# Optimization experiments

Measured on AMD Instinct MI355X. Metric: run time of the kernel, lower is better.

Reference implementation:

```python
"""One inference step (prompt group + sample group) of a hybrid gated-parallel decoder trunk.

Per layer (post-norm, DeepNorm residual scaling, adaLN conditioning on c):
  x <- LN1(alpha*x + 0.5*g1*SwiGLU_1(x*(1+s1)+b1))            (macaron half-step FFN)
  u  = x*(1+s2)+b2
  x <- LN2(alpha*x + g2*W_out(sig(gA)*P_A(RG-LRU branch) + sig(gB)*P_B(chunk-gMLP branch)))
  x <- LN3(alpha*x + 0.5*g3*SwiGLU_2(x*(1+s3)+b3))            (macaron half-step FFN)
The two token mixers read the same modulated input u through ONE combined input projection
whose columns are split into [rnn_x | rnn_gate | gmlp_u | gmlp_v | gate_A | gate_B].

Inputs:
  x_prompt   (BATCH, SEQ, D_MODEL)          positions 0..SEQ-1
  x_sample   (DEC_BATCH, DEC_SEQ, D_MODEL)  positions PAST_LEN..PAST_LEN+DEC_SEQ-1
  state_conv (DEPTH, DEC_BATCH, CONV_W-1, D_RNN)  last 3 conv-input rows of the RG-LRU branch
  state_h    (DEPTH, DEC_BATCH, D_RNN)            RG-LRU hidden state after PAST_LEN tokens
  c_prompt   (BATCH, D_MODEL), c_sample (DEC_BATCH, D_MODEL)  conditioning vectors
  weights (leading DEPTH axis).
Outputs (tuple):
  y_prompt        (BATCH, SEQ, D_MODEL)
  y_sample        (DEC_BATCH, DEC_SEQ, D_MODEL)
  new_conv_prompt (DEPTH, BATCH, CONV_W-1, D_RNN)
  new_h_prompt    (DEPTH, BATCH, D_RNN)
  new_conv_sample (DEPTH, DEC_BATCH, CONV_W-1, D_RNN)
  new_h_sample    (DEPTH, DEC_BATCH, D_RNN)
  new_v_sample    (DEPTH, DEC_BATCH, DEC_SEQ, D_GMLP)  normalised v rows of the new chunk
"""
import jax, jax.numpy as jnp
from jax import lax

D_MODEL = 2048
BATCH = 4
SEQ = 2048
DEPTH = 1
DEC_BATCH = 128
DEC_SEQ = 4

D_RNN = D_MODEL // 2
RNN_BLOCKS = 16
RNN_BW = D_RNN // RNN_BLOCKS
CONV_W = 4
LRU_C = 8.0
D_GMLP = D_MODEL // 2
CHUNK = 128
GMLP_GROUPS = 8
GMLP_GW = D_GMLP // GMLP_GROUPS
D_FF = 5632
ALPHA = (2.0 * DEPTH) ** 0.25
BETA = (8.0 * DEPTH) ** -0.25
LN_EPS = 1e-5
N_MOD = 9
IN_COLS = 2 * D_RNN + 2 * D_GMLP + 2 * D_MODEL


def layer_norm(x, g, b):
    xf = x.astype(jnp.float32)
    mu = jnp.mean(xf, axis=-1, keepdims=True)
    var = jnp.mean(jnp.square(xf - mu), axis=-1, keepdims=True)
    y = (xf - mu) * lax.rsqrt(var + LN_EPS)
    return (y * g.astype(jnp.float32) + b.astype(jnp.float32)).astype(x.dtype)


def swiglu(u, w_gu, w_down):
    gv = u @ w_gu
    g, v = jnp.split(gv, 2, axis=-1)
    return (jax.nn.silu(g) * v) @ w_down


def causal_conv(xpad, w, b):
    T = xpad.shape[1] - CONV_W + 1
    out = b
    for k in range(CONV_W):
        out = out + xpad[:, k:k + T] * w[k]
    return out


def rg_lru(x, h0, wa, ba, wx, bx, lam, reset_first):
    B, T, _ = x.shape
    f32 = jnp.float32
    xf = x.astype(f32)
    xb = xf.reshape(B, T, RNN_BLOCKS, RNN_BW)
    r = jax.nn.sigmoid(jnp.einsum('btnd,nde->btne', xb, wa.astype(f32)).reshape(B, T, D_RNN) + ba.astype(f32))
    i = jax.nn.sigmoid(jnp.einsum('btnd,nde->btne', xb, wx.astype(f32)).reshape(B, T, D_RNN) + bx.astype(f32))
    log_a = -LRU_C * r * jax.nn.softplus(-lam.astype(f32))
    a = jnp.exp(log_a)
    mult = jnp.sqrt(-jnp.expm1(2.0 * log_a))
    if reset_first:
        mult = jnp.where((jnp.arange(T) == 0)[None, :, None], 1.0, mult)
    bt = mult * i * xf

    def step(h, ab):
        a_t, b_t = ab
        h = a_t * h + b_t
        return h, h

    hT, ys = lax.scan(step, h0.astype(f32), (jnp.swapaxes(a, 0, 1), jnp.swapaxes(bt, 0, 1)))
    return jnp.swapaxes(ys, 0, 1), hT


def chunk_spatial_mix(v, w_s, b_s):
    B, T, _ = v.shape
    n = min(T, CHUNK)
    mask = jnp.tril(jnp.ones((n, n), dtype=bool))
    w = jnp.where(mask[None], w_s[:, :n, :n], 0.0)
    vb = v.reshape(B, T // n, n, GMLP_GROUPS, GMLP_GW)
    s = jnp.einsum('gts,bcsgd->bctgd', w, vb) + jnp.transpose(b_s[:, :n])[None, None, :, :, None]
    return s.reshape(B, T, D_GMLP)


def token_mixing(u, conv_buf, h0, reset_first, p):
    proj = u @ p['w_in']
    o1 = D_RNN
    o2 = o1 + D_RNN
    o3 = o2 + D_GMLP
    o4 = o3 + D_GMLP
    o5 = o4 + D_MODEL
    xr, gr, gu, gv, ga, gb = (proj[..., :o1], proj[..., o1:o2], proj[..., o2:o3],
                              proj[..., o3:o4], proj[..., o4:o5], proj[..., o5:])
    xpad = jnp.concatenate([conv_buf.astype(xr.dtype), xr], axis=1)
    new_buf = xpad[:, -(CONV_W - 1):]
    xc = causal_conv(xpad, p['conv_w'], p['conv_b'])
    y_lru, hT = rg_lru(xc, h0, p['lru_wa'], p['lru_ba'], p['lru_wx'], p['lru_bx'], p['lru_lambda'], reset_first)
    y_a = (y_lru.astype(u.dtype) * jax.nn.gelu(gr)) @ p['w_pa']
    vn = layer_norm(gv, p['gmlp_ln_g'], p['gmlp_ln_b'])
    s = chunk_spatial_mix(vn, p['gmlp_ws'], p['gmlp_bs'])
    y_b = (gu * s) @ p['w_pb']
    m = jax.nn.sigmoid(ga) * y_a + jax.nn.sigmoid(gb) * y_b
    return m @ p['w_out'], new_buf, hT.astype(u.dtype), vn


def decoder_layer(x, c, conv_buf, h0, reset_first, p):
    mod = jax.nn.silu(c) @ p['w_ada'] + p['b_ada']
    mod = mod.reshape(c.shape[0], 1, N_MOD, D_MODEL)
    sh1, sc1, g1, sh2, sc2, g2, sh3, sc3, g3 = [mod[:, :, k] for k in range(N_MOD)]
    ln_g, ln_b = p['ln_g'], p['ln_b']
    u = x * (1.0 + sc1) + sh1
    x = layer_norm(ALPHA * x + 0.5 * g1 * swiglu(u, p['ffn1_w_gu'], p['ffn1_w_down']), ln_g[0], ln_b[0])
    u = x * (1.0 + sc2) + sh2
    mix, new_buf, hT, vn = token_mixing(u, conv_buf, h0, reset_first, p)
    x = layer_norm(ALPHA * x + g2 * mix, ln_g[1], ln_b[1])
    u = x * (1.0 + sc3) + sh3
    x = layer_norm(ALPHA * x + 0.5 * g3 * swiglu(u, p['ffn2_w_gu'], p['ffn2_w_down']), ln_g[2], ln_b[2])
    return x, new_buf, hT, vn


def setup_inputs(seed: int = 0) -> dict:
    key = jax.random.key(seed)
    ks = jax.random.split(key, 32)
    f32 = jnp.float32
    L = DEPTH

    def nrm(k, shape, scale):
        return jax.random.normal(k, shape, f32) * scale

    a8 = jax.random.uniform(ks[20], (L, D_RNN), f32, 0.9, 0.999)
    a = a8 ** (1.0 / LRU_C)
    lam = jnp.log(a) - jnp.log1p(-a)
    return {
        'x_prompt': nrm(ks[0], (BATCH, SEQ, D_MODEL), 1.0),
        'x_sample': nrm(ks[1], (DEC_BATCH, DEC_SEQ, D_MODEL), 1.0),
        'state_conv': nrm(ks[2], (L, DEC_BATCH, CONV_W - 1, D_RNN), 1.0),
        'state_h': nrm(ks[3], (L, DEC_BATCH, D_RNN), 0.5),
        'c_prompt': nrm(ks[4], (BATCH, D_MODEL), 1.0),
        'c_sample': nrm(ks[5], (DEC_BATCH, D_MODEL), 1.0),
        'w_ada': nrm(ks[6], (L, D_MODEL, N_MOD * D_MODEL), 0.5 * D_MODEL ** -0.5),
        'b_ada': nrm(ks[7], (L, N_MOD * D_MODEL), 0.02),
        'ffn1_w_gu': nrm(ks[8], (L, D_MODEL, 2 * D_FF), D_MODEL ** -0.5),
        'ffn1_w_down': nrm(ks[9], (L, D_FF, D_MODEL), BETA * D_FF ** -0.5),
        'ffn2_w_gu': nrm(ks[10], (L, D_MODEL, 2 * D_FF), D_MODEL ** -0.5),
        'ffn2_w_down': nrm(ks[11], (L, D_FF, D_MODEL), BETA * D_FF ** -0.5),
        'w_in': nrm(ks[12], (L, D_MODEL, IN_COLS), D_MODEL ** -0.5),
        'conv_w': nrm(ks[13], (L, CONV_W, D_RNN), CONV_W ** -0.5),
        'conv_b': nrm(ks[14], (L, D_RNN), 0.02),
        'lru_wa': nrm(ks[15], (L, RNN_BLOCKS, RNN_BW, RNN_BW), RNN_BW ** -0.5),
        'lru_ba': nrm(ks[16], (L, D_RNN), 0.02),
        'lru_wx': nrm(ks[17], (L, RNN_BLOCKS, RNN_BW, RNN_BW), RNN_BW ** -0.5),
        'lru_bx': nrm(ks[18], (L, D_RNN), 0.02),
        'lru_lambda': lam,
        'gmlp_ln_g': 1.0 + nrm(ks[21], (L, D_GMLP), 0.02),
        'gmlp_ln_b': nrm(ks[22], (L, D_GMLP), 0.02),
        'gmlp_ws': nrm(ks[23], (L, GMLP_GROUPS, CHUNK, CHUNK), CHUNK ** -0.5),
        'gmlp_bs': 1.0 + nrm(ks[24], (L, GMLP_GROUPS, CHUNK), 0.1),
        'w_pa': nrm(ks[25], (L, D_RNN, D_MODEL), D_RNN ** -0.5),
        'w_pb': nrm(ks[26], (L, D_GMLP, D_MODEL), D_GMLP ** -0.5),
        'w_out': nrm(ks[27], (L, D_MODEL, D_MODEL), BETA * D_MODEL ** -0.5),
        'ln_g': 1.0 + nrm(ks[28], (L, 3, D_MODEL), 0.02),
        'ln_b': nrm(ks[29], (L, 3, D_MODEL), 0.02),
    }


def reference(x_prompt, x_sample, state_conv, state_h, c_prompt, c_sample,
              w_ada, b_ada, ffn1_w_gu, ffn1_w_down, ffn2_w_gu, ffn2_w_down,
              w_in, conv_w, conv_b, lru_wa, lru_ba, lru_wx, lru_bx, lru_lambda,
              gmlp_ln_g, gmlp_ln_b, gmlp_ws, gmlp_bs, w_pa, w_pb, w_out, ln_g, ln_b):
    yp, ys = x_prompt, x_sample
    bp = x_prompt.shape[0]
    conv_p, h_p, conv_s, h_s, v_s = [], [], [], [], []
    for l in range(DEPTH):
        p = {
            'w_ada': w_ada[l], 'b_ada': b_ada[l],
            'ffn1_w_gu': ffn1_w_gu[l], 'ffn1_w_down': ffn1_w_down[l],
            'ffn2_w_gu': ffn2_w_gu[l], 'ffn2_w_down': ffn2_w_down[l],
            'w_in': w_in[l], 'conv_w': conv_w[l], 'conv_b': conv_b[l],
            'lru_wa': lru_wa[l], 'lru_ba': lru_ba[l], 'lru_wx': lru_wx[l], 'lru_bx': lru_bx[l],
            'lru_lambda': lru_lambda[l],
            'gmlp_ln_g': gmlp_ln_g[l], 'gmlp_ln_b': gmlp_ln_b[l],
            'gmlp_ws': gmlp_ws[l], 'gmlp_bs': gmlp_bs[l],
            'w_pa': w_pa[l], 'w_pb': w_pb[l], 'w_out': w_out[l],
            'ln_g': ln_g[l], 'ln_b': ln_b[l],
        }
        zero_buf = jnp.zeros((bp, CONV_W - 1, D_RNN), x_prompt.dtype)
        zero_h = jnp.zeros((bp, D_RNN), jnp.float32)
        yp, cbp, hbp, _ = decoder_layer(yp, c_prompt, zero_buf, zero_h, True, p)
        ys, cbs, hbs, vns = decoder_layer(ys, c_sample, state_conv[l], state_h[l], False, p)
        conv_p.append(cbp)
        h_p.append(hbp)
        conv_s.append(cbs)
        h_s.append(hbs)
        v_s.append(vns)
    return (yp, ys, jnp.stack(conv_p), jnp.stack(h_p), jnp.stack(conv_s), jnp.stack(h_s), jnp.stack(v_s))
```

## Files before the change

### kernel.hip

```cpp
#include <hip/hip_runtime.h>
#include <hip/hip_cooperative_groups.h>
#include <cstdio>
#include <cstdint>
namespace cg = cooperative_groups;

#define REPEAT_PH -1
#ifndef ONE_LAUNCH
#define ONE_LAUNCH 1
#endif

#define LAS __attribute__((address_space(3)))
typedef unsigned short bf16_t;
typedef short bf16x8 __attribute__((ext_vector_type(8)));
typedef float f32x4 __attribute__((ext_vector_type(4)));
typedef float f32x2 __attribute__((ext_vector_type(2)));
typedef unsigned u32x4 __attribute__((ext_vector_type(4)));
typedef unsigned u32x2 __attribute__((ext_vector_type(2)));

constexpr int DM = 2048, NP = 8192, NS = 512, MR = NP + NS, DFF = 5632, DR = 1024, INC = 8192, NMOD = 9 * DM;
constexpr int SEQ = 2048, NSEG = 32, SEGL = 64;
constexpr float ALPHA = 1.189207115002721f;
constexpr float LN_EPS = 1e-5f;
constexpr int NWAVES = 8;

// ... 42 lines not shown
            int wgid = (int)L; { const int q = nwg / NXCD, r = nwg % NXCD, xcd = wgid % NXCD, off = wgid / NXCD; wgid = (xcd < r ? xcd * (q + 1) : r * (q + 1) + (xcd - r) * q) + off; }
            const int nig = WGM * nN, gid = wgid / nig, fm = gid * WGM, gsz = (nM - fm) < WGM ? (nM - fm) : WGM;
            u.pm = fm + ((wgid % nig) % gsz); u.pn = (wgid % nig) / gsz; u.nt = nt; u.ks = -1;
            u.a = A + (size_t)u.pm * tA; u.b = Bt + (size_t)u.pn * tB; return true; }
        L -= nwg; const int per = s_nM * nN;
        if (L >= (long)per * s_splits) return false;
        const int ks = (int)L / per, rem = (int)L % per;
        u.pm = s_pm0 + rem % s_nM; u.pn = rem / s_nM; u.nt = s_nt; u.ks = ks;
        u.a = A + (size_t)u.pm * tA + (size_t)ks * s_nt * (BK * 2); u.b = Bt + (size_t)u.pn * tB + (size_t)ks * s_nt * (BK * 2); return true;
    }
};

__device__ __forceinline__ unsigned cvt_pk_bf16(float lo, float hi) { unsigned r; asm volatile("v_cvt_pk_bf16_f32 %0, %1, %2" : "=v"(r) : "v"(lo), "v"(hi)); return r; }

struct EpiF32 {
    static constexpr bool PERM = false, HAS_MID = false;
    float* C; int ldc; const float* bias;
    __device__ __forceinline__ void mid(f32x4 (&acc)[2][2][4][2], const Unit& u, int wr, int wc, int fr, int fq) const {}
    __device__ __forceinline__ void operator()(const f32x4 (&acc)[2][2][4][2], const Unit& u, int wr, int wc, int fr, int fq) const {
        const int row0 = u.pm * BM + wr * 64 + fr, col0 = u.pn * BM + wc * 32 + 4 * fq;
        f32x4 bv[2][2];
#pragma unroll
        for (int bj = 0; bj < 2; ++bj)
#pragma unroll
            for (int n = 0; n < 2; ++n) bv[bj][n] = *(const f32x4*)(bias + col0 + bj * HALF + n * 16);
#pragma unroll
        for (int ai = 0; ai < 2; ++ai)
#pragma unroll
            for (int m = 0; m < 4; ++m) { float* rowp = C + (size_t)(row0 + ai * HALF + m * 16) * ldc + col0;
#pragma unroll
                for (int bj = 0; bj < 2; ++bj)
#pragma unroll
                    for (int n = 0; n < 2; ++n) *(f32x4*)(rowp + bj * HALF + n * 16) = acc[ai][bj][m][n] + bv[bj][n]; }
    }
};
struct EpiBf16 {
    static constexpr bool PERM = true, HAS_MID = false;
    bf16_t* O; int ldc; f32x2* STP;
    __device__ __forceinline__ void mid(f32x4 (&acc)[2][2][4][2], const Unit& u, int wr, int wc, int fr, int fq) const {}
    __device__ __forceinline__ void operator()(const f32x4 (&acc)[2][2][4][2], const Unit& u, int wr, int wc, int fr, int fq) const {
        const int row0 = u.pm * BM + wr * 64 + fr, col0 = u.pn * BM + wc * 32 + 8 * fq;
#pragma unroll
        for (int ai = 0; ai < 2; ++ai)
#pragma unroll
            for (int m = 0; m < 4; ++m) { bf16_t* rowp = O + (size_t)(row0 + ai * HALF + m * 16) * ldc + col0;
#pragma unroll
                for (int bj = 0; bj < 2; ++bj) { const f32x4 v0 = acc[ai][bj][m][0], v1 = acc[ai][bj][m][1];
                    u32x4 w; w.x = cvt_pk_bf16(v0[0], v0[1]); w.y = cvt_pk_bf16(v0[2], v0[3]); w.z = cvt_pk_bf16(v1[0], v1[1]); w.w = cvt_pk_bf16(v1[2], v1[3]);
                    *(u32x4*)(rowp + bj * HALF) = w; } }
        if (u.pn >= 12 && u.pn < 16) {
#pragma unroll
            for (int ai = 0; ai < 2; ++ai)
#pragma unroll
                for (int m = 0; m < 4; ++m) { float s = 0.f, q = 0.f;
#pragma unroll
                    for (int bj = 0; bj < 2; ++bj)
#pragma unroll
                        for (int n = 0; n < 2; ++n) { const f32x4 v = acc[ai][bj][m][n]; s += (v[0] + v[1]) + (v[2] + v[3]); q += (v[0] * v[0] + v[1] * v[1]) + (v[2] * v[2] + v[3] * v[3]); }
                    s += __shfl_xor(s, 16); q += __shfl_xor(q, 16); s += __shfl_xor(s, 32); q += __shfl_xor(q, 32);
                    if (fq == 0) STP[(size_t)(row0 + ai * HALF + m * 16) * 16 + (u.pn - 12) * 4 + wc] = (f32x2){s, q}; } }
    }
};
struct EpiSwiglu {
    static constexpr bool PERM = true, HAS_MID = false;
    bf16_t* H;
    __device__ __forceinline__ void mid(f32x4 (&acc)[2][2][4][2], const Unit& u, int wr, int wc, int fr, int fq) const {}
    __device__ __forceinline__ void operator()(const f32x4 (&acc)[2][2][4][2], const Unit& u, int wr, int wc, int fr, int fq) const {
        const int row0 = u.pm * BM + wr * 64 + fr, col0 = u.pn * HALF + wc * 32 + 8 * fq;
#pragma unroll
        for (int ai = 0; ai < 2; ++ai)
#pragma unroll
            for (int m = 0; m < 4; ++m) { bf16_t* rowp = H + (size_t)(row0 + ai * HALF + m * 16) * DFF + col0;
                float o[8];
#pragma unroll
                for (int n = 0; n < 2; ++n)
#pragma unroll
                    for (int j = 0; j < 4; ++j) { const float g = acc[ai][0][m][n][j], v = acc[ai][1][m][n][j]; o[n * 4 + j] = g * sigmoid_fast(g) * v; }
                u32x4 w; w.x = cvt_pk_bf16(o[0], o[1]); w.y = cvt_pk_bf16(o[2], o[3]); w.z = cvt_pk_bf16(o[4], o[5]); w.w = cvt_pk_bf16(o[6], o[7]);
                *(u32x4*)rowp = w; }
    }
};
struct EpiResid {
    static constexpr bool PERM = false, HAS_MID = false;
    const float* xp; const float* xs; float* X; const float* MOD; int gk; float coef; float* PART;
    __device__ __forceinline__ void mid(f32x4 (&acc)[2][2][4][2], const Unit& u, int wr, int wc, int fr, int fq) const {}
    __device__ __forceinline__ void operator()(const f32x4 (&acc)[2][2][4][2], const Unit& u, int wr, int wc, int fr, int fq) const {
        const int row0 = u.pm * BM + wr * 64 + fr, col0 = u.pn * BM + wc * 32 + 4 * fq;
        if (u.ks >= 0) {
#pragma unroll
            for (int ai = 0; ai < 2; ++ai)
#pragma unroll
                for (int m = 0; m < 4; ++m) { float* orow = PART + ((size_t)u.ks * NS + (row0 + ai * HALF + m * 16 - NP)) * DM + col0;
#pragma unroll
                    for (int bj = 0; bj < 2; ++bj)
#pragma unroll
                        for (int n = 0; n < 2; ++n) *(f32x4*)(orow + bj * HALF + n * 16) = acc[ai][bj][m][n]; }
            return; }
        const bool samp = u.pm >= NP / BM;
        f32x4 gv[2][2];
        if (!samp) { const float* md = MOD + (size_t)(u.pm >> 3) * NMOD + gk * DM + col0;
#pragma unroll
            for (int bj = 0; bj < 2; ++bj)
#pragma unroll
                for (int n = 0; n < 2; ++n) gv[bj][n] = *(const f32x4*)(md + bj * HALF + n * 16) * coef; }
#pragma unroll
        for (int ai = 0; ai < 2; ++ai)
#pragma unroll
            for (int m = 0; m < 4; ++m) { const int row = row0 + ai * HALF + m * 16;
                const float* xrow = (samp ? xs + (size_t)(row - NP) * DM : xp + (size_t)row * DM) + col0;
                if (samp) { const float* md = MOD + (size_t)(4 + ((row - NP) >> 2)) * NMOD + gk * DM + col0;
#pragma unroll
                    for (int bj = 0; bj < 2; ++bj)
#pragma unroll
                        for (int n = 0; n < 2; ++n) gv[bj][n] = *(const f32x4*)(md + bj * HALF + n * 16) * coef; }
                float* orow = X + (size_t)row * DM + col0;
#pragma unroll
                for (int bj = 0; bj < 2; ++bj)
#pragma unroll
                    for (int n = 0; n < 2; ++n) { const f32x4 xv = *(const f32x4*)(xrow + bj * HALF + n * 16); *(f32x4*)(orow + bj * HALF + n * 16) = xv * ALPHA + gv[bj][n] * acc[ai][bj][m][n]; }
                asm volatile("" ::: "memory"); }
    }
};
struct EpiMerge {
    static constexpr bool PERM = true, HAS_MID = true;
    const bf16_t* PROJ; bf16_t* O;
    __device__ __forceinline__ void mid(f32x4 (&acc)[2][2][4][2], const Unit& u, int wr, int wc, int fr, int fq) const {
        unsigned off = (unsigned)((u.pm * BM + wr * 64 + fr) * INC + u.pn * BM + wc * 32 + 8 * fq) * 2u;
        asm volatile("" : "+v"(off));
        const char* base = (const char*)PROJ;
#pragma unroll
        for (int ai = 0; ai < 2; ++ai) {
#pragma unroll
            for (int m = 0; m < 4; ++m) { const unsigned ro = off + (unsigned)((ai * HALF + m * 16) * INC * 2);
#pragma unroll
                for (int bj = 0; bj < 2; ++bj) { const u32x4 a = *(const u32x4*)(base + ro + (4096 + bj * HALF) * 2), b = *(const u32x4*)(base + ro + (6144 + bj * HALF) * 2);
#pragma unroll
                    for (int q = 0; q < 4; ++q) { const float a0 = fminf(fmaxf(bflo(a[q]), -30.f), 30.f), a1 = fminf(fmaxf(bfhi(a[q]), -30.f), 30.f), b0 = fminf(fmaxf(bflo(b[q]), -30.f), 30.f), b1 = fminf(fmaxf(bfhi(b[q]), -30.f), 30.f);
                        const float r0 = (1.0f + __expf(-b0)) * __builtin_amdgcn_rcpf(1.0f + __expf(-a0)), r1 = (1.0f + __expf(-b1)) * __builtin_amdgcn_rcpf(1.0f + __expf(-a1));
                        acc[ai][bj][m][q >> 1][(q & 1) * 2] *= r0; acc[ai][bj][m][q >> 1][(q & 1) * 2 + 1] *= r1; } } }
            asm volatile("" ::: "memory"); }
    }
    __device__ __forceinline__ void operator()(const f32x4 (&acc)[2][2][4][2], const Unit& u, int wr, int wc, int fr, int fq) const {
        const int row0 = u.pm * BM + wr * 64 + fr, col0 = u.pn * BM + wc * 32 + 8 * fq;
#pragma unroll
        for (int ai = 0; ai < 2; ++ai)
#pragma unroll
            for (int m = 0; m < 4; ++m) { const size_t row = (size_t)(row0 + ai * HALF + m * 16); const bf16_t* pr = PROJ + row * INC + 6144 + col0; bf16_t* orow = O + row * DM + col0;
#pragma unroll
                for (int bj = 0; bj < 2; ++bj) { const u32x4 b = *(const u32x4*)(pr + bj * HALF); u32x4 w;
#pragma unroll
                    for (int q = 0; q < 4; ++q) { const float b0 = fminf(fmaxf(bflo(b[q]), -30.f), 30.f), b1 = fminf(fmaxf(bfhi(b[q]), -30.f), 30.f);
                        w[q] = cvt_pk_bf16(acc[ai][bj][m][q >> 1][(q & 1) * 2] * sigmoid_fast(b0), acc[ai][bj][m][q >> 1][(q & 1) * 2 + 1] * sigmoid_fast(b1)); }
                    *(u32x4*)(orow + bj * HALF) = w; }
                asm volatile("" ::: "memory"); }
    }
};

template <class Epi, class Sched>
__device__ __forceinline__ void gemm_phase(LAS unsigned char* lds, const Gemm g, const Sched& S, const Epi& E) {
    int tid_ = threadIdx.x; asm volatile("" : "+v"(tid_));
    const int tid = tid_, wid = __builtin_amdgcn_readfirstlane(tid >> 6), lane = tid & 63, wr = wid >> 2, wc = wid & 3, fr = lane & 15, fq = lane >> 4;
    unsigned voffA[2], voffB[2];
#pragma unroll
    for (int i = 0; i < 2; ++i) { int R, C; stage_rc(tid * 16 + i * 8192, R, C); const int Rb = Epi::PERM ? ((R & ~31) + perm32(R & 31)) : R;
        voffA[i] = (unsigned)(R * g.lda + C) * 2u; voffB[i] = (unsigned)(Rb * g.ldb + C) * 2u; }
    const size_t kstep = (size_t)(BK * 2);
    const size_t hA = (size_t)HALF * g.lda * 2, hB = (size_t)HALF * g.ldb * 2;
    const unsigned ldsw = (unsigned)wid * 1024u;
    const int aoff = lds_byte(wr * 64 + fr, fq * 8), boff = lds_byte(wc * 32 + fr, fq * 8);
#define PG8_SA(b, h) (((b) * 2 + (h)) * HTB)
#define PG8_SB(b, h) ((4 + (b) * 2 + (h)) * HTB)
#define PG8_STAGE(bufoff, gbase, voff) do { _Pragma("unroll") for (int _i = 0; _i < 2; ++_i) \
        __builtin_amdgcn_global_load_lds((const unsigned*)((const char*)(gbase) + (voff)[_i]), (LAS unsigned*)(lds + (bufoff) + ldsw + _i * 8192), 16, 0, 0); } while (0)
#define PG8_LDA(dst, b, h) do { _Pragma("unroll") for (int m = 0; m < 4; ++m) _Pragma("unroll") for (int k = 0; k < 2; ++k) dst[m][k] = *(const LAS bf16x8*)(lds + PG8_SA(b, h) + aoff + m * 2048 + k * 1024); } while (0)
#define PG8_LDB(dst, b, h) do { _Pragma("unroll") for (int n = 0; n < 2; ++n) _Pragma("unroll") for (int k = 0; k < 2; ++k) dst[n][k] = *(const LAS bf16x8*)(lds + PG8_SB(b, h) + boff + n * 2048 + k * 1024); } while (0)
#define PG8_MMA(ai, bj, At, Bt) do { __builtin_amdgcn_s_setprio(1); _Pragma("unroll") for (int m = 0; m < 4; ++m) _Pragma("unroll") for (int n = 0; n < 2; ++n) _Pragma("unroll") for (int k = 0; k < 2; ++k) \
        acc[ai][bj][m][n] = __builtin_amdgcn_mfma_f32_16x16x32_bf16(Bt[n][k], At[m][k], acc[ai][bj][m][n], 0, 0, 0); __builtin_amdgcn_s_setprio(0); } while (0)
#define PG8_WAIT_V(n) asm volatile("s_waitcnt vmcnt(" #n ")" ::: "memory")
#define PG8_WAIT_L(n) asm volatile("s_waitcnt lgkmcnt(" #n ")" ::: "memory")
#define PG8_BAR __builtin_amdgcn_s_barrier()
#define PG8_SCHED __builtin_amdgcn_sched_barrier(0)
    Unit cur, nxt; int ui = 0;
    if (!S.next(0, cur)) return;
    f32x4 acc[2][2][4][2];
#pragma unroll
    for (int a = 0; a < 2; ++a)
#pragma unroll
        for (int b = 0; b < 2; ++b)
#pragma unroll
            for (int m = 0; m < 4; ++m)
#pragma unroll
                for (int n = 0; n < 2; ++n) acc[a][b][m][n] = (f32x4){0.f, 0.f, 0.f, 0.f};
    bf16x8 At[4][2], B0[2][2], B1[2][2];
    const char* cA = cur.a; const char* cB = cur.b;
    PG8_STAGE(PG8_SB(0, 0), cB, voffB); PG8_STAGE(PG8_SB(0, 1), cB + hB, voffB); PG8_STAGE(PG8_SA(0, 0), cA, voffA); PG8_STAGE(PG8_SA(0, 1), cA + hA, voffA);
    if (wr == 1) PG8_BAR;
    PG8_WAIT_V(2); PG8_BAR;
    PG8_STAGE(PG8_SB(1, 0), cB + kstep, voffB); PG8_STAGE(PG8_SA(1, 0), cA + kstep, voffA); PG8_STAGE(PG8_SB(1, 1), cB + hB + kstep, voffB);
    PG8_WAIT_V(6); PG8_BAR;
    for (;;) {
        const bool has_next = S.next(ui + 1, nxt);
        const char* nA = has_next ? nxt.a : cA; const char* nB = has_next ? nxt.b : cB;
// ... 178 lines not shown
            for (int r = 0; r < 4; ++r) { PR[(4 * fq + r) * 64 + 16 * et + fr] = dr[r]; PI[(4 * fq + r) * 64 + 16 * et + fr] = di[r]; } }
        LDS_WAIT();
#pragma unroll
        for (int t = 0; t < 16; ++t) {
            const float pr = PR[t * 64 + e] + ba, pi = PI[t * 64 + e] + bxv;
            const float rg = sigmoid_fast(pr), ig = sigmoid_fast(pi);
            const float la = sp8 * rg, a = __expf(la), x = 2.0f * la;
            const float em = -x * (1.0f + x * (0.5f + x * (0.16666667f + x * (0.041666668f + x * (0.0083333338f + x * 0.0013888889f)))));
            float mult = sqrtf(em);
            if (MODE != 2 && seg == 0 && tile == 0 && t == 0) mult = 1.0f;
            if (MODE == 2 && (t & 3) == 0) h = args.in[I_SH][(size_t)(b0 + tile * 4 + (t >> 2)) * DR + ch];
            h = a * h + mult * ig * xc[t];
            if (MODE == 0) P *= a;
            if (MODE != 0) { const size_t row = (size_t)(row0 + tile * 16 + t); YAB[row * DM + ch] = (bf16_t)f2bf(h * gelu_tanh(grv[t])); }
            if (MODE == 2) { const size_t bg = (size_t)(b0 + tile * 4 + (t >> 2)); if ((t & 3) == 3) out[O_HS + bg * DR + ch] = h; if ((t & 3) != 0) out[O_CS + (bg * 3 + (t & 3) - 1) * DR + ch] = xv[t]; }
            if (MODE == 1 && seg == NSEG - 1 && tile == 3) { if (t == 15) out[O_HP + (size_t)b * DR + ch] = h; if (t >= 13) out[O_CP + ((size_t)b * 3 + (t - 13)) * DR + ch] = xv[t]; }
        }
        LDS_WAIT();
    }
    if (MODE == 0) { SEGA[(size_t)(b * NSEG + seg) * DR + ch] = P; SEGH[(size_t)(b * NSEG + seg) * DR + ch] = h; }
}

template <int KIND> __device__ __forceinline__ void phase_body(const Args& args, const int ph, LAS unsigned char* lds) {

    int tid_ = threadIdx.x; asm volatile("" : "+v"(tid_));
    const int tid = tid_, lane = tid & 63, wave = __builtin_amdgcn_readfirstlane(tid >> 6);
    int bx_ = blockIdx.x; asm volatile("" : "+s"(bx_));
    const int G = gridDim.x, bx = bx_;
    const int gw = bx * NWAVES + wave, NGW = G * NWAVES;
    unsigned char* ws = args.ws; asm volatile("" : "+s"(ws));
    bf16_t* W1GU = (bf16_t*)(ws + OFF_W1GU); bf16_t* W1D = (bf16_t*)(ws + OFF_W1D); bf16_t* W2GU = (bf16_t*)(ws + OFF_W2GU); bf16_t* W2D = (bf16_t*)(ws + OFF_W2D);
    bf16_t* WIN = (bf16_t*)(ws + OFF_WIN); bf16_t* WPAB = (bf16_t*)(ws + OFF_WPAB); bf16_t* WOUT = (bf16_t*)(ws + OFF_WOUT); bf16_t* WADA = (bf16_t*)(ws + OFF_WADA);
    bf16_t* SC = (bf16_t*)(ws + OFF_SC); float* MOD = (float*)(ws + OFF_MOD); bf16_t* U = (bf16_t*)(ws + OFF_U); bf16_t* YAB = (bf16_t*)(ws + OFF_YAB);
    float* X = (float*)(ws + OFF_X); bf16_t* HP = (bf16_t*)(ws + OFF_HP); float* HL = (float*)(ws + OFF_HL); float* PP = (float*)(ws + OFF_PP);
    float* SEGA = (float*)(ws + OFF_SEG); float* SEGH = SEGA + 4 * NSEG * DR;
    float* out = args.out;

        if constexpr (KIND == 0) {
            LAS float* scr = (LAS float*)(lds + wave * 16384);
            constexpr int I_ADA = 32 * (NMOD / 32), I_GU = 32 * (2 * DFF / 32), I_D = (DFF / 64) * (DM / 32), I_IN = 32 * (INC / 32), I_PA = (DR / 64) * (DM / 32), I_OUT = 32 * (DM / 32);
            constexpr int NIT = I_ADA + 2 * I_GU + 2 * I_D + I_IN + 2 * I_PA + I_OUT;
            for (int it = gw; it < NIT; it += NGW) {
                int r = it;
                if (r < I_ADA) { transpose_item(args.in[I_WADA], NMOD, WADA, DM, 0, 0, scr, r, lane); continue; } r -= I_ADA;
                if (r < I_GU) { transpose_item(args.in[I_F1GU], 2 * DFF, W1GU, DM, 0, 1, scr, r, lane); continue; } r -= I_GU;
                if (r < I_D) { transpose_item(args.in[I_F1D], DM, W1D, DFF, 0, 0, scr, r, lane); continue; } r -= I_D;
                if (r < I_IN) { transpose_item(args.in[I_WIN], INC, WIN, DM, 0, 0, scr, r, lane); continue; } r -= I_IN;
                if (r < I_PA) { transpose_item(args.in[I_WPA], DM, WPAB, DM, 0, 0, scr, r, lane); continue; } r -= I_PA;
                if (r < I_PA) { transpose_item(args.in[I_WPB], DM, WPAB, DM, DR, 0, scr, r, lane); continue; } r -= I_PA;
                if (r < I_OUT) { transpose_item(args.in[I_WOUT], DM, WOUT, DM, 0, 0, scr, r, lane); continue; } r -= I_OUT;
                if (r < I_GU) { transpose_item(args.in[I_F2GU], 2 * DFF, W2GU, DM, 0, 1, scr, r, lane); continue; } r -= I_GU;
                transpose_item(args.in[I_F2D], DM, W2D, DFF, 0, 0, scr, r, lane);
            }
            for (int i = bx * 512 + tid; i < 256 * DM / 2; i += G * 512) { const int row = i / (DM / 2), c2 = (i % (DM / 2)) * 2;
                float v0 = 0.f, v1 = 0.f;
                if (row < 132) { const float* cp = row < 4 ? args.in[I_CP] + (size_t)row * DM : args.in[I_CS] + (size_t)(row - 4) * DM; const float a = cp[c2], b = cp[c2 + 1]; v0 = a / (1.0f + expf(-a)); v1 = b / (1.0f + expf(-b)); }
                ((unsigned*)SC)[i] = pk2(v0, v1); }
            for (int i = bx * 512 + tid; i < 2 * 16 * 64 * 64; i += G * 512) { const int gate = i >> 16, n = (i >> 12) & 15, e = (i >> 6) & 63, d = i & 63;
                ((bf16_t*)(ws + OFF_WLRU))[i] = (bf16_t)f2bf(args.in[gate ? I_LWX : I_LWA][(size_t)n * 4096 + d * 64 + e]); }
        }
        if constexpr (KIND == 1) {
            pg8::Gemm g{DM, DM}; pg8::TileSched S; S.init(SC, WADA, DM, DM, 256, NMOD, DM, G, bx);
            pg8::EpiF32 E{MOD, NMOD, args.in[I_BADA]};
            pg8::gemm_phase<pg8::EpiF32, pg8::TileSched>(lds, g, S, E);
        }
        if constexpr (KIND == 2) {
            for (int r = gw; r < MR; r += NGW) {
                const float* xr = r < NP ? args.in[I_XP] + (size_t)r * DM : args.in[I_XS] + (size_t)(r - NP) * DM;
                const float* md = MOD + (size_t)modrow(r) * NMOD;
#pragma unroll
                for (int j = 0; j < 8; ++j) { const int c = lane * 4 + 256 * j; const f32x4 x = *(const f32x4*)(xr + c), sh = *(const f32x4*)(md + c), sc = *(const f32x4*)(md + DM + c);
                    const f32x4 u = x * (1.0f + sc) + sh; u32x2 w; w.x = pk2(u[0], u[1]); w.y = pk2(u[2], u[3]); *(u32x2*)(U + (size_t)r * DM + c) = w; }
            }
        }
        if constexpr (KIND == 3) {
            pg8::Gemm g{DM, DM}; pg8::TileSched S; S.init(U, ph == 3 ? W1GU : W2GU, DM, DM, MR, 2 * DFF, DM, G, bx);
            pg8::EpiSwiglu E{HP};
            pg8::gemm_phase<pg8::EpiSwiglu, pg8::TileSched>(lds, g, S, E);
        }
        if constexpr (KIND == 4) {
            const int Kd = ph == 10 ? DM : DFF;
            pg8::Gemm g{Kd, Kd}; pg8::TileSched S; S.init(ph == 10 ? U : HP, ph == 4 ? W1D : (ph == 10 ? WOUT : W2D), Kd, Kd, NP, DM, Kd, G, bx);
            S.s_pm0 = NP / 256; S.s_nM = NS / 256; S.s_splits = ph == 10 ? 8 : 11; S.s_nt = ph == 10 ? 4 : 8;
            pg8::EpiResid E{ph == 4 ? args.in[I_XP] : X, ph == 4 ? args.in[I_XS] : X + (size_t)NP * DM, X, MOD, ph == 4 ? 2 : (ph == 10 ? 5 : 8), ph == 10 ? 1.0f : 0.5f, (float*)(ws + OFF_WADA)};
            pg8::gemm_phase<pg8::EpiResid, pg8::TileSched>(lds, g, S, E);
        }
        if constexpr (KIND == 5) {
            const int li = ph == 5 ? 0 : (ph == 11 ? 1 : 2);
            const float* lg = args.in[I_LNG] + li * DM; const float* lb = args.in[I_LNB] + li * DM;
            float* dst = ph == 14 ? out + O_Y : X;
            f32x4 lgv[8], lbv[8], nx[8];
#pragma unroll
            for (int j = 0; j < 8; ++j) { lgv[j] = *(const f32x4*)(lg + lane * 4 + 256 * j); lbv[j] = *(const f32x4*)(lb + lane * 4 + 256 * j); }
            int r = gw;
            if (r < NP) {
#pragma unroll
                for (int j = 0; j < 8; ++j) nx[j] = *(const f32x4*)(X + (size_t)r * DM + lane * 4 + 256 * j); }
            for (; r < MR; r += NGW) {
                f32x4 v[8]; float s = 0.f;
                if (r < NP) {
#pragma unroll
                    for (int j = 0; j < 8; ++j) v[j] = nx[j];
                } else {
                    const float* xsrc = li == 0 ? args.in[I_XS] + (size_t)(r - NP) * DM : X + (size_t)r * DM;
                    const float* gt = MOD + (size_t)modrow(r) * NMOD + (3 * li + 2) * DM; const float coef = li == 1 ? 1.0f : 0.5f;
                    const float* pt = (const float*)(ws + OFF_WADA) + (size_t)(r - NP) * DM;
#define SUMSLABS(NSL) _Pragma("unroll") for (int j = 0; j < 8; ++j) { const int c = lane * 4 + 256 * j; f32x4 a = *(const f32x4*)(pt + c); \
                        _Pragma("unroll") for (int k = 1; k < NSL; ++k) a += *(const f32x4*)(pt + (size_t)k * NS * DM + c); \
                        v[j] = *(const f32x4*)(xsrc + c) * ALPHA + *(const f32x4*)(gt + c) * coef * a; }
                    if (li == 1) { SUMSLABS(8) } else { SUMSLABS(11) }
#undef SUMSLABS
                }
                const int rn = r + NGW;
                if (rn < NP) {
#pragma unroll
                    for (int j = 0; j < 8; ++j) nx[j] = *(const f32x4*)(X + (size_t)rn * DM + lane * 4 + 256 * j); }
#pragma unroll
                for (int j = 0; j < 8; ++j) s += (v[j][0] + v[j][1]) + (v[j][2] + v[j][3]);
                const float mean = wave_sum(s) * (1.0f / DM); float q = 0.f;
#pragma unroll
                for (int j = 0; j < 8; ++j) { v[j] = v[j] - mean; q += (v[j][0] * v[j][0] + v[j][1] * v[j][1]) + (v[j][2] * v[j][2] + v[j][3] * v[j][3]); }
                const float rstd = 1.0f / sqrtf(wave_sum(q) * (1.0f / DM) + LN_EPS);
                const float* md = MOD + (size_t)modrow(r) * NMOD + (3 * (li + 1)) * DM;
#pragma unroll
                for (int j = 0; j < 8; ++j) { const int c = lane * 4 + 256 * j; const f32x4 y = v[j] * rstd * lgv[j] + lbv[j];
                    *(f32x4*)(dst + (size_t)r * DM + c) = y;
                    if (ph != 14) { const f32x4 sh = *(const f32x4*)(md + c), sc = *(const f32x4*)(md + DM + c); const f32x4 u = y * (1.0f + sc) + sh; u32x2 w; w.x = pk2(u[0], u[1]); w.y = pk2(u[2], u[3]); *(u32x2*)(U + (size_t)r * DM + c) = w; } }
            }
        }
        if constexpr (KIND == 6) {
            pg8::Gemm g{DM, DM}; pg8::TileSched S; S.init(U, WIN, DM, DM, MR, INC, DM, G, bx);
            pg8::EpiBf16 E{HP, INC, (f32x2*)(ws + OFF_STP)};
            pg8::gemm_phase<pg8::EpiBf16, pg8::TileSched>(lds, g, S, E);
        }
        if constexpr (KIND == 7) {
            const bf16_t* PROJ = HP; const bf16_t* WLRU = (const bf16_t*)(ws + OFF_WLRU);
            for (int it = gw; it < 2048; it += NGW) lru_item<0>(args, PROJ, WLRU, YAB, SEGA, SEGH, out, lds + wave * 10496, it, lane);
            for (int it = (gw * 4) % NGW + (gw * 4) / NGW; it < 512; it += NGW) lru_item<2>(args, PROJ, WLRU, YAB, SEGA, SEGH, out, lds + wave * 10496, it, lane);
            __syncthreads();
            {
                LAS bf16_t* VN = (LAS bf16_t*)lds;
                LAS bf16_t* WT = (LAS bf16_t*)(lds + 34816);
                LAS float* st = (LAS float*)(lds + 69632);
                const float* lg = args.in[I_GLNG]; const float* lb = args.in[I_GLNB];
                const int fr = lane & 15, fq = lane >> 4;
                int g_loaded = -1;
                for (int it = bx; it < 512; it += G) {
                    const int g = it & 7, pc = it >> 3, b = pc >> 4, c = pc & 15, row0 = b * SEQ + c * 128;
                    __syncthreads();
                    if (g != g_loaded) { g_loaded = g;
                        for (int i = tid; i < 128 * 32; i += 512) { const int t = i >> 5, s4 = (i & 31) * 4; const f32x4 w = *(const f32x4*)(args.in[I_GWS] + (size_t)g * 16384 + t * 128 + s4);
                            u32x2 o; o.x = pk2(s4 + 0 <= t ? w[0] : 0.f, s4 + 1 <= t ? w[1] : 0.f); o.y = pk2(s4 + 2 <= t ? w[2] : 0.f, s4 + 3 <= t ? w[3] : 0.f); *(LAS u32x2*)(WT + t * 136 + s4) = o; } }
                    if (tid < 128) { const f32x4* sp = (const f32x4*)((const f32x2*)(ws + OFF_STP) + (size_t)(row0 + tid) * 16); float s = 0.f, q = 0.f;
#pragma unroll
                        for (int j = 0; j < 8; ++j) { const f32x4 v = sp[j]; s += v[0] + v[2]; q += v[1] + v[3]; }
                        const float mean = s * (1.0f / DR), var = fmaxf(q * (1.0f / DR) - mean * mean, 0.f);
                        st[tid * 2] = mean; st[tid * 2 + 1] = 1.0f / sqrtf(var + LN_EPS); }
                    __syncthreads();
#pragma unroll
                    for (int i = 0; i < 4; ++i) { const int task = tid + 512 * i, s = task >> 4, dc = task & 15, chn = g * 128 + dc * 8;
                        const u32x4 p = *(const u32x4*)(PROJ + (size_t)(row0 + s) * INC + 3072 + chn); const float mean = st[s * 2], rstd = st[s * 2 + 1];
                        const f32x4 g0 = *(const f32x4*)(lg + chn), g1 = *(const f32x4*)(lg + chn + 4), b0v = *(const f32x4*)(lb + chn), b1v = *(const f32x4*)(lb + chn + 4);
                        u32x4 o; o.x = pk2((bflo(p[0]) - mean) * rstd * g0[0] + b0v[0], (bfhi(p[0]) - mean) * rstd * g0[1] + b0v[1]); o.y = pk2((bflo(p[1]) - mean) * rstd * g0[2] + b0v[2], (bfhi(p[1]) - mean) * rstd * g0[3] + b0v[3]);
                        o.z = pk2((bflo(p[2]) - mean) * rstd * g1[0] + b1v[0], (bfhi(p[2]) - mean) * rstd * g1[1] + b1v[1]); o.w = pk2((bflo(p[3]) - mean) * rstd * g1[2] + b1v[2], (bfhi(p[3]) - mean) * rstd * g1[3] + b1v[3]);
                        *(LAS u32x4*)(VN + s * 136 + dc * 8) = o; }
                    __syncthreads();
                    bf16x8 vf[4];
#pragma unroll
                    for (int kc = 0; kc < 4; ++kc) { short tmp[8];
#pragma unroll
                        for (int j = 0; j < 8; ++j) tmp[j] = (short)VN[(32 * kc + 8 * fq + j) * 136 + 16 * wave + fr];
                        vf[kc] = (bf16x8){tmp[0], tmp[1], tmp[2], tmp[3], tmp[4], tmp[5], tmp[6], tmp[7]}; }
#pragma unroll
                    for (int tt = 0; tt < 8; ++tt) { f32x4 acc = (f32x4){0.f, 0.f, 0.f, 0.f};
#pragma unroll
                        for (int kc = 0; kc <= (16 * tt + 15) / 32; ++kc) { const bf16x8 wf = *(const LAS bf16x8*)(WT + (16 * tt + fr) * 136 + 32 * kc + 8 * fq); acc = __builtin_amdgcn_mfma_f32_16x16x32_bf16(vf[kc], wf, acc, 0, 0, 0); }
                        const int t = 16 * tt + fr, col = g * 128 + 16 * wave + 4 * fq; const size_t row = (size_t)(row0 + t);
                        const float bsv = args.in[I_GBS][g * 128 + t]; const u32x2 gu = *(const u32x2*)(PROJ + row * INC + 2048 + col);
                        u32x2 o; o.x = pk2(bflo(gu.x) * (acc[0] + bsv), bfhi(gu.x) * (acc[1] + bsv)); o.y = pk2(bflo(gu.y) * (acc[2] + bsv), bfhi(gu.y) * (acc[3] + bsv));
                        *(u32x2*)(YAB + row * DM + DR + col) = o; }
                }
            }
            for (int bg = NGW - 1 - gw; bg < 128; bg += NGW) {
                float vnv[4][16];
#pragma unroll
                for (int t = 0; t < 4; ++t) { const bf16_t* gvp = PROJ + (size_t)(NP + bg * 4 + t) * INC + 3072;
                    const u32x4 p0 = *(const u32x4*)(gvp + lane * 8), p1 = *(const u32x4*)(gvp + 512 + lane * 8);
#pragma unroll
                    for (int q = 0; q < 4; ++q) { vnv[t][2 * q] = bflo(p0[q]); vnv[t][2 * q + 1] = bfhi(p0[q]); vnv[t][8 + 2 * q] = bflo(p1[q]); vnv[t][8 + 2 * q + 1] = bfhi(p1[q]); }
                    float s = 0.f, qq = 0.f; { const f32x4* sp = (const f32x4*)((const f32x2*)(ws + OFF_STP) + (size_t)(NP + bg * 4 + t) * 16);
#pragma unroll
                        for (int j = 0; j < 8; ++j) { const f32x4 v = sp[j]; s += v[0] + v[2]; qq += v[1] + v[3]; } }
                    const float mean = s * (1.0f / DR), rstd = 1.0f / sqrtf(fmaxf(qq * (1.0f / DR) - mean * mean, 0.f) + LN_EPS);
#pragma unroll
                    for (int q = 0; q < 16; ++q) { const int chn = (q >> 3) * 512 + lane * 8 + (q & 7); vnv[t][q] = (vnv[t][q] - mean) * rstd * args.in[I_GLNG][chn] + args.in[I_GLNB][chn]; }
                    float* vo = out + O_VS + (size_t)(bg * 4 + t) * DR;
#pragma unroll
                    for (int j = 0; j < 2; ++j) { *(f32x4*)(vo + j * 512 + lane * 8) = (f32x4){vnv[t][j * 8 + 0], vnv[t][j * 8 + 1], vnv[t][j * 8 + 2], vnv[t][j * 8 + 3]};
                        *(f32x4*)(vo + j * 512 + lane * 8 + 4) = (f32x4){vnv[t][j * 8 + 4], vnv[t][j * 8 + 5], vnv[t][j * 8 + 6], vnv[t][j * 8 + 7]}; }
                }
#pragma unroll
                for (int j = 0; j < 2; ++j) { const int g = (lane >> 4) + 4 * j; const float* wg = args.in[I_GWS] + (size_t)g * 16384; const float* bsg = args.in[I_GBS] + g * 128;
#pragma unroll
                    for (int t = 0; t < 4; ++t) { const size_t row = (size_t)NP + bg * 4 + t; const u32x4 gu = *(const u32x4*)(PROJ + row * INC + 2048 + j * 512 + lane * 8); float o[8];
#pragma unroll
                        for (int q = 0; q < 8; ++q) { float acc = bsg[t];
#pragma unroll
                            for (int s = 0; s < 4; ++s) if (s <= t) acc += wg[t * 128 + s] * vnv[s][j * 8 + q];
                            const float guv = (q & 1) ? bfhi(gu[q >> 1]) : bflo(gu[q >> 1]); o[q] = guv * acc; }
                        u32x4 w; w.x = pk2(o[0], o[1]); w.y = pk2(o[2], o[3]); w.z = pk2(o[4], o[5]); w.w = pk2(o[6], o[7]);
                        *(u32x4*)(YAB + row * DM + DR + j * 512 + lane * 8) = w; } }
// ... 77 lines not shown
```

Baseline: 1.982 ms.

## Store prompt-path residual stream and pre-LN sums in bf16 workspace buffers

The residual GEMM epilogue for prompt rows now writes the pre-LayerNorm sum as bf16 into a workspace buffer and reads the previous residual in bf16, except for the first FFN phase, which reads the fp32 input. The LayerNorm phase is split into a prompt loop that reads the bf16 buffer and writes a bf16 residual copy, and a separate sample loop that keeps the fp32 path with split-K partial slabs. This roughly halves the HBM traffic of the prompt residual read/write around three LayerNorms, which are bandwidth-bound over 8192x2048 rows, and removes per-row branching. The trade-off is reduced precision of the residual stream.

```diff
diff --git a/kernel.hip b/kernel.hip
--- a/kernel.hip
+++ b/kernel.hip
@@ -148,7 +148,7 @@
 };
 struct EpiResid {
     static constexpr bool PERM = false, HAS_MID = false;
-    const float* xp; const float* xs; float* X; const float* MOD; int gk; float coef; float* PART;
+    const float* xp; const bf16_t* xb; bf16_t* ZB; const float* MOD; int gk; float coef; float* PART;
     __device__ __forceinline__ void mid(f32x4 (&acc)[2][2][4][2], const Unit& u, int wr, int wc, int fr, int fq) const {}
     __device__ __forceinline__ void operator()(const f32x4 (&acc)[2][2][4][2], const Unit& u, int wr, int wc, int fr, int fq) const {
         const int row0 = u.pm * BM + wr * 64 + fr, col0 = u.pn * BM + wc * 32 + 4 * fq;
@@ -162,9 +162,10 @@
 #pragma unroll
                         for (int n = 0; n < 2; ++n) *(f32x4*)(orow + bj * HALF + n * 16) = acc[ai][bj][m][n]; }
             return; }
-        const bool samp = u.pm >= NP / BM;
+        unsigned offE = (unsigned)(row0 * DM + col0);
+        asm volatile("" : "+v"(offE));
         f32x4 gv[2][2];
-        if (!samp) { const float* md = MOD + (size_t)(u.pm >> 3) * NMOD + gk * DM + col0;
+        { const float* md = MOD + (size_t)(u.pm >> 3) * NMOD + gk * DM + col0;
 #pragma unroll
             for (int bj = 0; bj < 2; ++bj)
 #pragma unroll
@@ -172,18 +173,23 @@
 #pragma unroll
         for (int ai = 0; ai < 2; ++ai)
 #pragma unroll
-            for (int m = 0; m < 4; ++m) { const int row = row0 + ai * HALF + m * 16;
-                const float* xrow = (samp ? xs + (size_t)(row - NP) * DM : xp + (size_t)row * DM) + col0;
-                if (samp) { const float* md = MOD + (size_t)(4 + ((row - NP) >> 2)) * NMOD + gk * DM + col0;
+            for (int m = 0; m < 4; ++m) { const unsigned off = offE + (unsigned)((ai * HALF + m * 16) * DM);
+                f32x4 xv[2][2];
+                if (xb) {
 #pragma unroll
                     for (int bj = 0; bj < 2; ++bj)
 #pragma unroll
-                        for (int n = 0; n < 2; ++n) gv[bj][n] = *(const f32x4*)(md + bj * HALF + n * 16) * coef; }
-                float* orow = X + (size_t)row * DM + col0;
+                        for (int n = 0; n < 2; ++n) { const u32x2 p = *(const u32x2*)(xb + off + bj * HALF + n * 16); xv[bj][n] = (f32x4){bflo(p.x), bfhi(p.x), bflo(p.y), bfhi(p.y)}; }
+                } else {
+#pragma unroll
+                    for (int bj = 0; bj < 2; ++bj)
+#pragma unroll
+                        for (int n = 0; n < 2; ++n) xv[bj][n] = *(const f32x4*)(xp + off + bj * HALF + n * 16);
+                }
 #pragma unroll
                 for (int bj = 0; bj < 2; ++bj)
 #pragma unroll
-                    for (int n = 0; n < 2; ++n) { const f32x4 xv = *(const f32x4*)(xrow + bj * HALF + n * 16); *(f32x4*)(orow + bj * HALF + n * 16) = xv * ALPHA + gv[bj][n] * acc[ai][bj][m][n]; }
+                    for (int n = 0; n < 2; ++n) { const f32x4 z = xv[bj][n] * ALPHA + gv[bj][n] * acc[ai][bj][m][n]; u32x2 w; w.x = cvt_pk_bf16(z[0], z[1]); w.y = cvt_pk_bf16(z[2], z[3]); *(u32x2*)(ZB + off + bj * HALF + n * 16) = w; }
                 asm volatile("" ::: "memory"); }
     }
 };
@@ -528,51 +534,60 @@
             const int Kd = ph == 10 ? DM : DFF;
             pg8::Gemm g{Kd, Kd}; pg8::TileSched S; S.init(ph == 10 ? U : HP, ph == 4 ? W1D : (ph == 10 ? WOUT : W2D), Kd, Kd, NP, DM, Kd, G, bx);
             S.s_pm0 = NP / 256; S.s_nM = NS / 256; S.s_splits = ph == 10 ? 8 : 11; S.s_nt = ph == 10 ? 4 : 8;
-            pg8::EpiResid E{ph == 4 ? args.in[I_XP] : X, ph == 4 ? args.in[I_XS] : X + (size_t)NP * DM, X, MOD, ph == 4 ? 2 : (ph == 10 ? 5 : 8), ph == 10 ? 1.0f : 0.5f, (float*)(ws + OFF_WADA)};
+            pg8::EpiResid E{args.in[I_XP], ph == 4 ? (const bf16_t*)nullptr : (const bf16_t*)(ws + OFF_X + 32 * MiB), (bf16_t*)(ws + OFF_X), MOD, ph == 4 ? 2 : (ph == 10 ? 5 : 8), ph == 10 ? 1.0f : 0.5f, (float*)(ws + OFF_WADA)};
             pg8::gemm_phase<pg8::EpiResid, pg8::TileSched>(lds, g, S, E);
         }
         if constexpr (KIND == 5) {
             const int li = ph == 5 ? 0 : (ph == 11 ? 1 : 2);
             const float* lg = args.in[I_LNG] + li * DM; const float* lb = args.in[I_LNB] + li * DM;
-            float* dst = ph == 14 ? out + O_Y : X;
-            f32x4 lgv[8], lbv[8], nx[8];
+            const bf16_t* ZB = (const bf16_t*)(ws + OFF_X); bf16_t* XB = (bf16_t*)(ws + OFF_X + 32 * MiB);
+            f32x4 lgv[8], lbv[8]; u32x2 nx[8];
 #pragma unroll
             for (int j = 0; j < 8; ++j) { lgv[j] = *(const f32x4*)(lg + lane * 4 + 256 * j); lbv[j] = *(const f32x4*)(lb + lane * 4 + 256 * j); }
+#define LN_STATS(v) float s = 0.f; \
+                _Pragma("unroll") for (int j = 0; j < 8; ++j) s += (v[j][0] + v[j][1]) + (v[j][2] + v[j][3]); \
+                const float mean = wave_sum(s) * (1.0f / DM); float q = 0.f; \
+                _Pragma("unroll") for (int j = 0; j < 8; ++j) { v[j] = v[j] - mean; q += (v[j][0] * v[j][0] + v[j][1] * v[j][1]) + (v[j][2] * v[j][2] + v[j][3] * v[j][3]); } \
+                const float rstd = 1.0f / sqrtf(wave_sum(q) * (1.0f / DM) + LN_EPS);
             int r = gw;
             if (r < NP) {
 #pragma unroll
-                for (int j = 0; j < 8; ++j) nx[j] = *(const f32x4*)(X + (size_t)r * DM + lane * 4 + 256 * j); }
-            for (; r < MR; r += NGW) {
-                f32x4 v[8]; float s = 0.f;
-                if (r < NP) {
-#pragma unroll
-                    for (int j = 0; j < 8; ++j) v[j] = nx[j];
-                } else {
-                    const float* xsrc = li == 0 ? args.in[I_XS] + (size_t)(r - NP) * DM : X + (size_t)r * DM;
-                    const float* gt = MOD + (size_t)modrow(r) * NMOD + (3 * li + 2) * DM; const float coef = li == 1 ? 1.0f : 0.5f;
-                    const float* pt = (const float*)(ws + OFF_WADA) + (size_t)(r - NP) * DM;
-#define SUMSLABS(NSL) _Pragma("unroll") for (int j = 0; j < 8; ++j) { const int c = lane * 4 + 256 * j; f32x4 a = *(const f32x4*)(pt + c); \
-                        _Pragma("unroll") for (int k = 1; k < NSL; ++k) a += *(const f32x4*)(pt + (size_t)k * NS * DM + c); \
-                        v[j] = *(const f32x4*)(xsrc + c) * ALPHA + *(const f32x4*)(gt + c) * coef * a; }
-                    if (li == 1) { SUMSLABS(8) } else { SUMSLABS(11) }
-#undef SUMSLABS
-                }
+                for (int j = 0; j < 8; ++j) nx[j] = *(const u32x2*)(ZB + (size_t)r * DM + lane * 4 + 256 * j); }
+            for (; r < NP; r += NGW) {
+                f32x4 v[8];
+#pragma unroll
+                for (int j = 0; j < 8; ++j) v[j] = (f32x4){bflo(nx[j].x), bfhi(nx[j].x), bflo(nx[j].y), bfhi(nx[j].y)};
                 const int rn = r + NGW;
                 if (rn < NP) {
 #pragma unroll
-                    for (int j = 0; j < 8; ++j) nx[j] = *(const f32x4*)(X + (size_t)rn * DM + lane * 4 + 256 * j); }
-#pragma unroll
-                for (int j = 0; j < 8; ++j) s += (v[j][0] + v[j][1]) + (v[j][2] + v[j][3]);
-                const float mean = wave_sum(s) * (1.0f / DM); float q = 0.f;
-#pragma unroll
-                for (int j = 0; j < 8; ++j) { v[j] = v[j] - mean; q += (v[j][0] * v[j][0] + v[j][1] * v[j][1]) + (v[j][2] * v[j][2] + v[j][3] * v[j][3]); }
-                const float rstd = 1.0f / sqrtf(wave_sum(q) * (1.0f / DM) + LN_EPS);
+                    for (int j = 0; j < 8; ++j) nx[j] = *(const u32x2*)(ZB + (size_t)rn * DM + lane * 4 + 256 * j); }
+                LN_STATS(v)
+                const float* md = MOD + (size_t)(r >> 11) * NMOD + (3 * (li + 1)) * DM;
+#pragma unroll
+                for (int j = 0; j < 8; ++j) { const int c = lane * 4 + 256 * j; const f32x4 y = v[j] * rstd * lgv[j] + lbv[j];
+                    if (ph == 14) *(f32x4*)(out + O_Y + (size_t)r * DM + c) = y;
+                    else { u32x2 w; w.x = pk2(y[0], y[1]); w.y = pk2(y[2], y[3]); *(u32x2*)(XB + (size_t)r * DM + c) = w;
+                        const f32x4 sh = *(const f32x4*)(md + c), sc = *(const f32x4*)(md + DM + c); const f32x4 u = y * (1.0f + sc) + sh; u32x2 w2; w2.x = pk2(u[0], u[1]); w2.y = pk2(u[2], u[3]); *(u32x2*)(U + (size_t)r * DM + c) = w2; } }
+            }
+            for (r = NP + gw; r < MR; r += NGW) {
+                f32x4 v[8];
+                const float* xsrc = li == 0 ? args.in[I_XS] + (size_t)(r - NP) * DM : X + (size_t)r * DM;
+                const float* gt = MOD + (size_t)modrow(r) * NMOD + (3 * li + 2) * DM; const float coef = li == 1 ? 1.0f : 0.5f;
+                const float* pt = (const float*)(ws + OFF_WADA) + (size_t)(r - NP) * DM;
+#define SUMSLABS(NSL) _Pragma("unroll") for (int j = 0; j < 8; ++j) { const int c = lane * 4 + 256 * j; f32x4 a = *(const f32x4*)(pt + c); \
+                    _Pragma("unroll") for (int k = 1; k < NSL; ++k) a += *(const f32x4*)(pt + (size_t)k * NS * DM + c); \
+                    v[j] = *(const f32x4*)(xsrc + c) * ALPHA + *(const f32x4*)(gt + c) * coef * a; }
+                if (li == 1) { SUMSLABS(8) } else { SUMSLABS(11) }
+#undef SUMSLABS
+                LN_STATS(v)
                 const float* md = MOD + (size_t)modrow(r) * NMOD + (3 * (li + 1)) * DM;
 #pragma unroll
                 for (int j = 0; j < 8; ++j) { const int c = lane * 4 + 256 * j; const f32x4 y = v[j] * rstd * lgv[j] + lbv[j];
-                    *(f32x4*)(dst + (size_t)r * DM + c) = y;
-                    if (ph != 14) { const f32x4 sh = *(const f32x4*)(md + c), sc = *(const f32x4*)(md + DM + c); const f32x4 u = y * (1.0f + sc) + sh; u32x2 w; w.x = pk2(u[0], u[1]); w.y = pk2(u[2], u[3]); *(u32x2*)(U + (size_t)r * DM + c) = w; } }
+                    if (ph == 14) *(f32x4*)(out + O_Y + (size_t)r * DM + c) = y;
+                    else { *(f32x4*)(X + (size_t)r * DM + c) = y;
+                        const f32x4 sh = *(const f32x4*)(md + c), sc = *(const f32x4*)(md + DM + c); const f32x4 u = y * (1.0f + sc) + sh; u32x2 w2; w2.x = pk2(u[0], u[1]); w2.y = pk2(u[2], u[3]); *(u32x2*)(U + (size_t)r * DM + c) = w2; } }
             }
+#undef LN_STATS
         }
         if constexpr (KIND == 6) {
             pg8::Gemm g{DM, DM}; pg8::TileSched S; S.init(U, WIN, DM, DM, MR, INC, DM, G, bx);
```

Measured after the change: 1.957 ms. Within noise of the previous version (-1.2%).
